# Kernel tuning notes

Measured on AMD Instinct MI355X. Metric: run time of the kernel, lower is better.

Reference implementation:

```python
"""Hybrid bidirectional encoder layer: parallel RG-LRU and MLA branches merged by gates, then a squared-ReLU MLP.

For each layer:
  h = x + W_out( g_A * P_A(RGLRU_branch(n)) + g_B * P_B(MLA_branch(n)) ),  n = RMSNorm(x)
  x = h + W_down( relu(RMSNorm(h) W_up)^2 )
The result passes through one final RMSNorm.

The same parameter arrays are applied to two request groups:
  x_prompt (BATCH, SEQ, D_MODEL)         -> y_prompt (BATCH, SEQ, D_MODEL)
  x_sample (DEC_BATCH, DEC_SEQ, D_MODEL) -> y_sample (DEC_BATCH, DEC_SEQ, D_MODEL)
All weights carry a leading DEPTH axis.
"""
import jax, jax.numpy as jnp
from jax import lax

D_MODEL = 4096
BATCH = 1
SEQ = 8192
DEPTH = 1
DEC_BATCH = 8
DEC_SEQ = 2048

LRU_WIDTH = D_MODEL
LRU_HEADS = 16
LRU_BLOCK = LRU_WIDTH // LRU_HEADS
CONV_WIDTH = 4
CONV_LEFT = 2
LRU_C = 8.0
MLA_HEADS = 32
Q_LORA = 1024
KV_LORA = 512
QK_NOPE = 128
QK_ROPE = 64
V_HEAD = 128
QK_HEAD = QK_NOPE + QK_ROPE
MLA_WIDTH = MLA_HEADS * V_HEAD
ROPE_THETA = 10000.0
Q_BLOCK = 128
D_FF = 4 * D_MODEL
N_BRANCH = 2
EPS = 1e-6
IN_COLS = 2 * LRU_WIDTH + Q_LORA + KV_LORA + QK_ROPE + N_BRANCH * D_MODEL
IN_SPLITS = (LRU_WIDTH,
             2 * LRU_WIDTH,
             2 * LRU_WIDTH + Q_LORA,
             2 * LRU_WIDTH + Q_LORA + KV_LORA,
             2 * LRU_WIDTH + Q_LORA + KV_LORA + QK_ROPE)


def rmsnorm(x, g):
    xf = x.astype(jnp.float32)
    y = xf * lax.rsqrt(jnp.mean(jnp.square(xf), axis=-1, keepdims=True) + EPS)
    return (y * g.astype(jnp.float32)).astype(x.dtype)


def rope_tables(seq):
    inv = 1.0 / (ROPE_THETA ** (jnp.arange(0, QK_ROPE, 2, dtype=jnp.float32) / QK_ROPE))
    ang = jnp.arange(seq, dtype=jnp.float32)[:, None] * inv[None, :]
    return jnp.cos(ang), jnp.sin(ang)


def apply_rope(x, cos, sin):
    xf = x.astype(jnp.float32)
    x1, x2 = xf[..., :QK_ROPE // 2], xf[..., QK_ROPE // 2:]
    return jnp.concatenate([x1 * cos - x2 * sin, x1 * sin + x2 * cos], axis=-1).astype(x.dtype)


def centred_depthwise_conv(x, w, b):
    s = x.shape[1]
    xp = jnp.pad(x, ((0, 0), (CONV_LEFT, CONV_WIDTH - 1 - CONV_LEFT), (0, 0)))
    out = b
    for k in range(CONV_WIDTH):
        out = out + xp[:, k:k + s] * w[k]
    return out


def block_diag_linear(x, w, b):
    xb = x.reshape(x.shape[:-1] + (LRU_HEADS, LRU_BLOCK))
    y = jnp.einsum('bshi,hij->bshj', xb, w) + b
    return y.reshape(x.shape)


def rglru_scan(x, w_a, b_a, w_x, b_x, lam, reverse):
    r = jax.nn.sigmoid(block_diag_linear(x, w_a, b_a).astype(jnp.float32))
    i = jax.nn.sigmoid(block_diag_linear(x, w_x, b_x).astype(jnp.float32))
    log_a = -LRU_C * r * jax.nn.softplus(-lam.astype(jnp.float32))
    a = jnp.exp(log_a)
    u = jnp.sqrt(-jnp.expm1(2.0 * log_a)) * (i * x.astype(jnp.float32))

    def combine(left, right):
        a1, b1 = left
        a2, b2 = right
        return a1 * a2, a2 * b1 + b2

    _, h = lax.associative_scan(combine, (a, u), reverse=reverse, axis=1)
    return h


def mla_attention(q_nope, q_pe, k_nope, k_pe, v):
    b, s, h, _ = q_nope.shape
    nb = s // Q_BLOCK
    scale = QK_HEAD ** -0.5

    def to_blocks(t):
        return jnp.moveaxis(t.reshape((b, nb, Q_BLOCK) + t.shape[2:]), 1, 0)

    def one_block(args):
        qn, qp = args
        sc = (jnp.einsum('bqhd,bkhd->bhqk', qn, k_nope, preferred_element_type=jnp.float32)
              + jnp.einsum('bqhr,bkr->bhqk', qp, k_pe, preferred_element_type=jnp.float32)) * scale
        p = jax.nn.softmax(sc, axis=-1).astype(v.dtype)
        return jnp.einsum('bhqk,bkhd->bqhd', p, v)

    o = lax.map(one_block, (to_blocks(q_nope), to_blocks(q_pe)))
    return jnp.moveaxis(o, 0, 1).reshape(b, s, h * V_HEAD)


def hybrid_mixer(xn, w_in, conv_w, conv_b, lru_wa, lru_ba, lru_wx, lru_bx, lru_lam,
                 q_norm, w_q_up, kv_norm, w_kv_up, w_lru_proj, w_mla_proj, w_out):
    b, s, _ = xn.shape
    dt = xn.dtype
    z = xn @ w_in
    x_lru, y_lru, c_q, c_kv, k_rope, gate_logits = jnp.split(z, IN_SPLITS, axis=-1)

    xc = centred_depthwise_conv(x_lru, conv_w, conv_b)
    h = (rglru_scan(xc, lru_wa[0], lru_ba[0], lru_wx[0], lru_bx[0], lru_lam[0], False)
         + rglru_scan(xc, lru_wa[1], lru_ba[1], lru_wx[1], lru_bx[1], lru_lam[1], True))
    o_lru = (h.astype(dt) * jax.nn.gelu(y_lru)) @ w_lru_proj

    cos, sin = rope_tables(s)
    q = (rmsnorm(c_q, q_norm) @ w_q_up).reshape(b, s, MLA_HEADS, QK_HEAD)
    q_nope = q[..., :QK_NOPE]
    q_pe = apply_rope(q[..., QK_NOPE:], cos[None, :, None, :], sin[None, :, None, :])
    kv = (rmsnorm(c_kv, kv_norm) @ w_kv_up).reshape(b, s, MLA_HEADS, QK_NOPE + V_HEAD)
    k_nope = kv[..., :QK_NOPE]
    v = kv[..., QK_NOPE:]
    k_pe = apply_rope(k_rope, cos[None], sin[None])
    o_mla = mla_attention(q_nope, q_pe, k_nope, k_pe, v) @ w_mla_proj

    g = jax.nn.sigmoid(gate_logits.astype(jnp.float32))
    g_a, g_b = g[..., :D_MODEL], g[..., D_MODEL:]
    merged = (g_a * o_lru.astype(jnp.float32) + g_b * o_mla.astype(jnp.float32)).astype(dt)
    return merged @ w_out


def trunk(x, norm1, w_in, conv_w, conv_b, lru_wa, lru_ba, lru_wx, lru_bx, lru_lam,
          q_norm, w_q_up, kv_norm, w_kv_up, w_lru_proj, w_mla_proj, w_out,
          norm2, w_up, w_down, norm_f):
    for l in range(DEPTH):
        x = x + hybrid_mixer(rmsnorm(x, norm1[l]), w_in[l], conv_w[l], conv_b[l],
                             lru_wa[l], lru_ba[l], lru_wx[l], lru_bx[l], lru_lam[l],
                             q_norm[l], w_q_up[l], kv_norm[l], w_kv_up[l],
                             w_lru_proj[l], w_mla_proj[l], w_out[l])
        u = jnp.square(jax.nn.relu(rmsnorm(x, norm2[l]) @ w_up[l]))
        x = x + u @ w_down[l]
    return rmsnorm(x, norm_f)


def setup_inputs(seed: int = 0) -> dict:
    key = jax.random.key(seed)
    ks = jax.random.split(key, 24)
    f32 = jnp.float32

    def nrm(k, shape, fan_in):
        return jax.random.normal(k, shape, f32) * (fan_in ** -0.5)

    def gain(k, shape):
        return 1.0 + 0.01 * jax.random.normal(k, shape, f32)

    def bias(k, shape):
        return 0.01 * jax.random.normal(k, shape, f32)

    u = jax.random.uniform(ks[10], (DEPTH, 2, LRU_WIDTH), f32, 0.9, 0.999)
    s = u ** (1.0 / LRU_C)
    lru_lam = jnp.log(s) - jnp.log1p(-s)

    return {
        "x_prompt": jax.random.normal(ks[0], (BATCH, SEQ, D_MODEL), f32),
        "x_sample": jax.random.normal(ks[1], (DEC_BATCH, DEC_SEQ, D_MODEL), f32),
        "norm1": gain(ks[2], (DEPTH, D_MODEL)),
        "w_in": nrm(ks[3], (DEPTH, D_MODEL, IN_COLS), D_MODEL),
        "conv_w": nrm(ks[4], (DEPTH, CONV_WIDTH, LRU_WIDTH), CONV_WIDTH),
        "conv_b": bias(ks[5], (DEPTH, LRU_WIDTH)),
        "lru_wa": nrm(ks[6], (DEPTH, 2, LRU_HEADS, LRU_BLOCK, LRU_BLOCK), LRU_BLOCK),
        "lru_ba": bias(ks[7], (DEPTH, 2, LRU_HEADS, LRU_BLOCK)),
        "lru_wx": nrm(ks[8], (DEPTH, 2, LRU_HEADS, LRU_BLOCK, LRU_BLOCK), LRU_BLOCK),
        "lru_bx": bias(ks[9], (DEPTH, 2, LRU_HEADS, LRU_BLOCK)),
        "lru_lam": lru_lam,
        "q_norm": gain(ks[11], (DEPTH, Q_LORA)),
        "w_q_up": nrm(ks[12], (DEPTH, Q_LORA, MLA_HEADS * QK_HEAD), Q_LORA),
        "kv_norm": gain(ks[13], (DEPTH, KV_LORA)),
        "w_kv_up": nrm(ks[14], (DEPTH, KV_LORA, MLA_HEADS * (QK_NOPE + V_HEAD)), KV_LORA),
        "w_lru_proj": nrm(ks[15], (DEPTH, LRU_WIDTH, D_MODEL), LRU_WIDTH),
        "w_mla_proj": nrm(ks[16], (DEPTH, MLA_WIDTH, D_MODEL), MLA_WIDTH),
        "w_out": nrm(ks[17], (DEPTH, D_MODEL, D_MODEL), D_MODEL),
        "norm2": gain(ks[18], (DEPTH, D_MODEL)),
        "w_up": nrm(ks[19], (DEPTH, D_MODEL, D_FF), D_MODEL),
        "w_down": nrm(ks[20], (DEPTH, D_FF, D_MODEL), D_FF),
        "norm_f": gain(ks[21], (D_MODEL,)),
    }


def reference(x_prompt, x_sample, norm1, w_in, conv_w, conv_b, lru_wa, lru_ba, lru_wx, lru_bx,
              lru_lam, q_norm, w_q_up, kv_norm, w_kv_up, w_lru_proj, w_mla_proj, w_out,
              norm2, w_up, w_down, norm_f):
    y_prompt = trunk(x_prompt, norm1, w_in, conv_w, conv_b, lru_wa, lru_ba, lru_wx, lru_bx,
                     lru_lam, q_norm, w_q_up, kv_norm, w_kv_up, w_lru_proj, w_mla_proj, w_out,
                     norm2, w_up, w_down, norm_f)
    y_sample = trunk(x_sample, norm1, w_in, conv_w, conv_b, lru_wa, lru_ba, lru_wx, lru_bx,
                     lru_lam, q_norm, w_q_up, kv_norm, w_kv_up, w_lru_proj, w_mla_proj, w_out,
                     norm2, w_up, w_down, norm_f)
    return (y_prompt, y_sample)
```

## Files before the change

kernel.hip:

```cpp
#include <hip/hip_runtime.h>
#include <cstdio>
#include <cstdint>

#ifndef MK_N_LAUNCHES
#define MK_N_LAUNCHES 0
#endif
#ifndef NAIVE_GEMM
#define NAIVE_GEMM 0
#endif

#define GAS __attribute__((address_space(1)))
#define LAS __attribute__((address_space(3)))
typedef unsigned short bf16_t;
typedef short bf16x8 __attribute__((ext_vector_type(8)));
typedef short s16x4 __attribute__((ext_vector_type(4)));
typedef float f32x2 __attribute__((ext_vector_type(2)));
typedef float f32x4 __attribute__((ext_vector_type(4)));
typedef float f32x16 __attribute__((ext_vector_type(16)));
typedef unsigned u32x2 __attribute__((ext_vector_type(2)));
typedef unsigned u32x4 __attribute__((ext_vector_type(4)));

__device__ __forceinline__ unsigned cvt_pk_bf16(float lo, float hi) { unsigned r; asm volatile("v_cvt_pk_bf16_f32 %0, %1, %2" : "=v"(r) : "v"(lo), "v"(hi)); return r; }
__device__ __forceinline__ unsigned pk4_fp8(float a, float b, float c, float d) { unsigned w;
    asm("v_cvt_pk_fp8_f32 %0, %1, %2" : "=v"(w) : "v"(a), "v"(b)); asm("v_cvt_pk_fp8_f32 %0, %1, %2 op_sel:[0,0,1]" : "+v"(w) : "v"(c), "v"(d)); return w; }
// ... 34 lines not shown
constexpr size_t WS_WIN = WS_WDN + 128 * MiB;
constexpr size_t WS_XN8 = WS_WIN + 78 * MiB;
constexpr size_t WS_WG = WS_XN8 + 64 * MiB;
constexpr size_t WS_WQ = WS_WG + 8 * MiB;
constexpr size_t WS_WKV = WS_WQ + 12 * MiB;
constexpr size_t WS_WLP = WS_WKV + 8 * MiB;
constexpr size_t WS_WMP = WS_WLP + 32 * MiB;
constexpr size_t WS_WO = WS_WMP + 32 * MiB;
constexpr size_t WS_XN = WS_WO + 32 * MiB;
constexpr size_t WS_Z = WS_XN + 64 * MiB;
constexpr size_t WS_XC = WS_Z + 284 * MiB;
constexpr size_t WS_CQN = WS_XC + 64 * MiB;
constexpr size_t WS_CKVN = WS_CQN + 16 * MiB;
constexpr size_t WS_KPE = WS_CKVN + 8 * MiB;
constexpr size_t WS_SUM = WS_KPE + 1 * MiB;
constexpr size_t WS_G = WS_SUM + 4 * MiB;
constexpr size_t WS_Q = WS_G + 256 * MiB;
constexpr size_t WS_O = WS_Q + 96 * MiB;
constexpr size_t WS_END = WS_O + 64 * MiB;
constexpr size_t WS_N2ALL = WS_WIN;
constexpr size_t WS_HALL = WS_N2ALL + 192 * MiB;
constexpr size_t WS_N2I8 = WS_HALL + 768 * MiB;
static_assert(WS_N2I8 + 96 * MiB <= WS_END, "MLP-stage overlay");

constexpr int CW_TMO = 0, CW_CODE = 1, CW_DIAG = 2, CW_BAR = 4096;

namespace pg8 {
constexpr int BM = 256, BK = 64, HALF = 128, HTB = HALF * BK * 2, STAGE_BYTES = 8 * HTB, NXCD = 8, WGM = 8;
__host__ __device__ __forceinline__ int lds_byte(int r, int c) { const int st = (r >> 4) * 2 + (c >> 5), rr = r & 15, cc = c & 31, ob = rr * 64 + cc * 2; return st * 1024 + (ob ^ (((ob >> 9) & 1) << 5)); }
__host__ __device__ __forceinline__ void stage_rc(int b, int& R, int& C) { const int st = b / 1024, sb = b % 1024, swz = sb ^ (((sb >> 9) & 1) << 5); R = (st >> 1) * 16 + swz / 64; C = (st & 1) * 32 + (swz % 64) / 2; }
__host__ __device__ __forceinline__ int perm32(int rho) { const int n = rho >> 4, i = rho & 15; return 8 * (i >> 2) + 4 * n + (i & 3); }

struct Unit { int pm, pn; };
struct Gemm { const bf16_t* A; const bf16_t* Bt; int M, N, K, lda, ldb, a_pn_shift, a_pn_stride; int a_gp; size_t a_gs; };

struct StaticOrder {
    int nM, nN, nwg, G, c;
    __host__ __device__ void init(int M, int N, int G_, int c_) { nM = M / BM; nN = N / BM; nwg = nM * nN; G = G_; c = c_; }
    __host__ __device__ bool next(int i, Unit& u) const {
        const long L = (long)i * G + c; if (L >= nwg) return false;
        int wgid = (int)L; { const int q = nwg / NXCD, r = nwg % NXCD, xcd = wgid % NXCD, off = wgid / NXCD; wgid = (xcd < r ? xcd * (q + 1) : r * (q + 1) + (xcd - r) * q) + off; }
        const int nig = WGM * nN, gid = wgid / nig, fm = gid * WGM, gsz = (nM - fm) < WGM ? (nM - fm) : WGM;
        u.pm = fm + ((wgid % nig) % gsz); u.pn = (wgid % nig) / gsz; return true;
    }
};

__device__ __forceinline__ u32x4 pack8(const f32x4 v0, const f32x4 v1) { u32x4 w; w.x = cvt_pk_bf16(v0[0], v0[1]); w.y = cvt_pk_bf16(v0[2], v0[3]); w.z = cvt_pk_bf16(v1[0], v1[1]); w.w = cvt_pk_bf16(v1[2], v1[3]); return w; }
__device__ __forceinline__ void unpack8(const u32x4 w, f32x4& v0, f32x4& v1) { v0 = (f32x4){bf_lo(w.x), bf_hi(w.x), bf_lo(w.y), bf_hi(w.y)}; v1 = (f32x4){bf_lo(w.z), bf_hi(w.z), bf_lo(w.w), bf_hi(w.w)}; }

struct EpiZ {
    static constexpr bool PERM = true;
    bf16_t* O; int ldc; int pn_off; float scale;
    __device__ __forceinline__ void operator()(const f32x4 (&acc)[2][2][4][2], const Unit& u, int wr, int wc, int fr, int fq) const {
        const int pn = u.pn + pn_off;
        const int row0 = u.pm * BM + wr * 64 + fr, col0 = pn * BM + wc * 32 + 8 * fq;
        const int act = (pn >= 16 && pn < 32) ? 1 : (pn >= 39 ? 2 : 0);
#pragma unroll
        for (int ai = 0; ai < 2; ++ai)
#pragma unroll
            for (int m = 0; m < 4; ++m) { bf16_t* rowp = O + (size_t)(row0 + ai * HALF + m * 16) * ldc + col0;
#pragma unroll
                for (int bj = 0; bj < 2; ++bj) { f32x4 v0 = acc[ai][bj][m][0] * scale, v1 = acc[ai][bj][m][1] * scale;
                    if (act == 1) {
#pragma unroll
                        for (int j = 0; j < 4; ++j) { v0[j] = gelu_tanh(v0[j]); v1[j] = gelu_tanh(v1[j]); } }
                    else if (act == 2) {
#pragma unroll
                        for (int j = 0; j < 4; ++j) { v0[j] = fast_sigmoid(v0[j]); v1[j] = fast_sigmoid(v1[j]); } }
                    *(u32x4*)(rowp + bj * HALF) = pack8(v0, v1); } }
    }
};
template <int ACT> struct EpiBf16 {
    static constexpr bool PERM = true;
    bf16_t* O; int ldc; float scale; const float* rs2 = nullptr;
    __device__ __forceinline__ void operator()(const f32x4 (&acc)[2][2][4][2], const Unit& u, int wr, int wc, int fr, int fq) const {
        const int row0 = u.pm * BM + wr * 64 + fr, col0 = u.pn * BM + wc * 32 + 8 * fq;
        float rr[2][4];
#pragma unroll
        for (int ai = 0; ai < 2; ++ai)
#pragma unroll
            for (int m = 0; m < 4; ++m) rr[ai][m] = rs2 ? rs2[row0 + ai * HALF + m * 16] : 1.0f;
#pragma unroll
        for (int ai = 0; ai < 2; ++ai)
#pragma unroll
            for (int m = 0; m < 4; ++m) { bf16_t* rowp = O + (size_t)(row0 + ai * HALF + m * 16) * ldc + col0;
#pragma unroll
                for (int bj = 0; bj < 2; ++bj) { f32x4 v0 = acc[ai][bj][m][0] * scale, v1 = acc[ai][bj][m][1] * scale;
                    if (ACT == 1) {
#pragma unroll
                        for (int j = 0; j < 4; ++j) { const float a = fmaxf(v0[j], 0.f), b = fmaxf(v1[j], 0.f); v0[j] = a * a; v1[j] = b * b; }
                        if (rs2) { v0 = v0 * rr[ai][m]; v1 = v1 * rr[ai][m]; } }
                    *(u32x4*)(rowp + bj * HALF) = pack8(v0, v1); } }
    }
};
struct EpiLru {
    static constexpr bool PERM = true;
    bf16_t* G; const bf16_t* XC; const float* gbias; const float* sp8l2;
    f32x2* SUM; LAS f32x2* xch;
    template <int MB> static __device__ __forceinline__ void stage(float& A, float& H, bool mine_first) {
        const float pA = __builtin_bit_cast(float, __builtin_amdgcn_ds_swizzle(__builtin_bit_cast(int, A), (MB << 10) | 0x1f));
        const float pH = __builtin_bit_cast(float, __builtin_amdgcn_ds_swizzle(__builtin_bit_cast(int, H), (MB << 10) | 0x1f));
        H = mine_first ? __builtin_fmaf(pA, H, pH) : __builtin_fmaf(A, pH, H); A *= pA;
    }
    __device__ __forceinline__ void operator()(const f32x4 (&acc)[2][2][4][2], const Unit& u, int wr, int wc, int fr, int fq) const {
        const int hb = u.pn >> 2, dir = (u.pn >> 1) & 1, half = u.pn & 1, j0 = half * 128 + wc * 32 + 8 * fq, row0 = u.pm * BM + wr * 64 + 4 * fr;
        const float* bp = gbias + hb * 1024 + (2 * dir) * 256 + j0;
        const f32x4 br0 = *(const f32x4*)(bp), br1 = *(const f32x4*)(bp + 4), bi0 = *(const f32x4*)(bp + 256), bi1 = *(const f32x4*)(bp + 260);
        const f32x4 sp0 = *(const f32x4*)(sp8l2 + dir * 4096 + hb * 256 + j0), sp1 = *(const f32x4*)(sp8l2 + dir * 4096 + hb * 256 + j0 + 4);
        const bool fwd = dir == 0;
        const bool f1 = ((fr & 1) == 0) == fwd, f2 = ((fr & 2) == 0) == fwd, f4 = ((fr & 4) == 0) == fwd, f8 = ((fr & 8) == 0) == fwd;
        float Ar[2][8], Hr[2][8];
#pragma unroll
        for (int ai = 0; ai < 2; ++ai) {
#pragma unroll
            for (int m = 0; m < 4; ++m) { const size_t row = (size_t)(row0 + ai * HALF + m);
                f32x4 x0, x1; unpack8(*(const u32x4*)(XC + row * 4096 + hb * 256 + j0), x0, x1);
                f32x4 l0, l1, u0, u1; float As[8], Hs[8];
#pragma unroll
                for (int e = 0; e < 4; ++e) {
                    { const float r = fast_sigmoid(acc[ai][0][m][0][e] + br0[e]), i = fast_sigmoid(acc[ai][1][m][0][e] + bi0[e]); const float la = -r * sp0[e], a = __builtin_amdgcn_exp2f(la);
                      l0[e] = la; u0[e] = __builtin_amdgcn_sqrtf(__builtin_fmaf(-a, a, 1.0f)) * i * x0[e]; As[e] = a; Hs[e] = u0[e]; }
                    { const float r = fast_sigmoid(acc[ai][0][m][1][e] + br1[e]), i = fast_sigmoid(acc[ai][1][m][1][e] + bi1[e]); const float la = -r * sp1[e], a = __builtin_amdgcn_exp2f(la);
                      l1[e] = la; u1[e] = __builtin_amdgcn_sqrtf(__builtin_fmaf(-a, a, 1.0f)) * i * x1[e]; As[4 + e] = a; Hs[4 + e] = u1[e]; } }
                bf16_t* gp = G + row * 16384 + hb * 1024 + (2 * dir) * 256 + j0;
// ... 146 lines not shown
    asm volatile("" : "+v"(tid), "+s"(lda), "+s"(ldb));
    const int wid = __builtin_amdgcn_readfirstlane(tid >> 6), lane = tid & 63, wr = wid >> 2, wc = wid & 3, fr = lane & 15, fq = lane >> 4;
    const int K = g.K, nt = K / BK;
    unsigned voffA[2], voffB[2];
#pragma unroll
    for (int i = 0; i < 2; ++i) { int R, C; stage_rc(tid * 16 + i * 8192, R, C); const int Rb = Epi::PERM ? ((R & ~31) + perm32(R & 31)) : R;
        const int Ra = APERM ? ((R & ~63) + 4 * (R & 15) + ((R >> 4) & 3)) : R;
        voffA[i] = (unsigned)(Ra * lda + C) * 2u; voffB[i] = (unsigned)(Rb * ldb + C) * 2u; }
    const size_t kstep = (size_t)(BK * 2);
    const size_t hstepA = (size_t)HALF * lda * 2, hstepB = (size_t)HALF * ldb * 2;
    const size_t tstepA = 2 * hstepA, tstepB = 2 * hstepB;
    const unsigned ldsw = (unsigned)wid * 1024u;
    const int aoff = lds_byte(wr * 64 + fr, fq * 8), boff = lds_byte(wc * 32 + fr, fq * 8);
#define PG8_SA(b, h) (((b) * 2 + (h)) * HTB)
#define PG8_SB(b, h) ((4 + (b) * 2 + (h)) * HTB)
#define PG8_STAGE(bufoff, gbase, voff) do { _Pragma("unroll") for (int _i = 0; _i < 2; ++_i) \
        __builtin_amdgcn_global_load_lds((const unsigned*)((const char*)(gbase) + (voff)[_i]), (LAS unsigned*)(lds + (bufoff) + ldsw + _i * 8192), 16, 0, 0); } while (0)
#define PG8_LDA(dst, b, h) do { _Pragma("unroll") for (int m = 0; m < 4; ++m) _Pragma("unroll") for (int k = 0; k < 2; ++k) dst[m][k] = *(const LAS bf16x8*)(lds + PG8_SA(b, h) + aoff + m * 2048 + k * 1024); } while (0)
#define PG8_LDB(dst, b, h) do { _Pragma("unroll") for (int n = 0; n < 2; ++n) _Pragma("unroll") for (int k = 0; k < 2; ++k) dst[n][k] = *(const LAS bf16x8*)(lds + PG8_SB(b, h) + boff + n * 2048 + k * 1024); } while (0)
#define PG8_MMA(ai, bj, At, Bt) do { __builtin_amdgcn_s_setprio(1); _Pragma("unroll") for (int m = 0; m < 4; ++m) _Pragma("unroll") for (int n = 0; n < 2; ++n) { \
        if constexpr (F8) { typedef int v8i_ __attribute__((ext_vector_type(8))); typedef int v4i_ __attribute__((ext_vector_type(4))); \
            const v4i_ b0_ = __builtin_bit_cast(v4i_, Bt[n][0]), b1_ = __builtin_bit_cast(v4i_, Bt[n][1]), a0_ = __builtin_bit_cast(v4i_, At[m][0]), a1_ = __builtin_bit_cast(v4i_, At[m][1]); \
            const v8i_ bb_ = __builtin_shufflevector(b0_, b1_, 0, 1, 2, 3, 4, 5, 6, 7), aa_ = __builtin_shufflevector(a0_, a1_, 0, 1, 2, 3, 4, 5, 6, 7); \
            asm volatile("v_mfma_f32_16x16x128_f8f6f4 %0, %1, %2, %0" : "+v"(acc[ai][bj][m][n]) : "v"(bb_), "v"(aa_)); (void)f8scale_; } \
        else if constexpr (I8) { typedef int v4i_ __attribute__((ext_vector_type(4))); v4i_ c_ = __builtin_bit_cast(v4i_, acc[ai][bj][m][n]); \
            _Pragma("unroll") for (int k = 0; k < 2; ++k) c_ = __builtin_amdgcn_mfma_i32_16x16x64_i8(__builtin_bit_cast(v4i_, Bt[n][k]), __builtin_bit_cast(v4i_, At[m][k]), c_, 0, 0, 0); \
            acc[ai][bj][m][n] = __builtin_bit_cast(f32x4, c_); } \
        else { _Pragma("unroll") for (int k = 0; k < 2; ++k) acc[ai][bj][m][n] = __builtin_amdgcn_mfma_f32_16x16x32_bf16(Bt[n][k], At[m][k], acc[ai][bj][m][n], 0, 0, 0); } } \
        __builtin_amdgcn_s_setprio(0); } while (0)
#define PG8_WAIT_V(n) asm volatile("s_waitcnt vmcnt(" #n ")" ::: "memory")
#define PG8_WAIT_L(n) asm volatile("s_waitcnt lgkmcnt(" #n ")" ::: "memory")
#define PG8_BAR __builtin_amdgcn_s_barrier()
#define PG8_SCHED __builtin_amdgcn_sched_barrier(0)
#define PG8_ABASE(u) ((const char*)g.A + (g.a_gp ? (size_t)((u).pm / g.a_gp) * g.a_gs + (size_t)((u).pm % g.a_gp) * tstepA : (size_t)(u).pm * tstepA) + (size_t)((u).pn >> g.a_pn_shift) * (size_t)g.a_pn_stride * 2)
    Unit cur, nxt; int ui = 0;
    if (!S.next(0, cur)) return;
    int f8scale_ = 0x7f7f7f7f; asm volatile("" : "+v"(f8scale_));
    f32x4 acc[2][2][4][2];
#pragma unroll
    for (int a = 0; a < 2; ++a)
#pragma unroll
        for (int b = 0; b < 2; ++b)
#pragma unroll
            for (int m = 0; m < 4; ++m)
#pragma unroll
                for (int n = 0; n < 2; ++n) acc[a][b][m][n] = (f32x4){0.f, 0.f, 0.f, 0.f};
    bf16x8 At[4][2], B0[2][2], B1[2][2];
    const char* cA = PG8_ABASE(cur); const char* cB = (const char*)g.Bt + (size_t)cur.pn * tstepB;
    if constexpr (SP2) {
        PG8_STAGE(PG8_SB(0, 0), cB, voffB); PG8_STAGE(PG8_SB(0, 1), cB + hstepB, voffB); PG8_STAGE(PG8_SA(0, 0), cA, voffA); PG8_STAGE(PG8_SA(0, 1), cA + hstepA, voffA);
        if (wr == 1) PG8_BAR;
        PG8_WAIT_V(2); PG8_BAR;
        PG8_STAGE(PG8_SB(1, 0), cB + kstep, voffB); PG8_STAGE(PG8_SA(1, 0), cA + kstep, voffA); PG8_STAGE(PG8_SB(1, 1), cB + hstepB + kstep, voffB);
        PG8_WAIT_V(6); PG8_BAR;
    } else {
        PG8_STAGE(PG8_SB(0, 0), cB, voffB); PG8_STAGE(PG8_SA(0, 0), cA, voffA); PG8_STAGE(PG8_SB(0, 1), cB + hstepB, voffB); PG8_STAGE(PG8_SA(0, 1), cA + hstepA, voffA);
        if (wr == 1) PG8_BAR;
        PG8_WAIT_V(4); PG8_BAR;
        PG8_STAGE(PG8_SB(1, 0), cB + kstep, voffB); PG8_STAGE(PG8_SA(1, 0), cA + kstep, voffA); PG8_STAGE(PG8_SB(1, 1), cB + hstepB + kstep, voffB);
        PG8_WAIT_V(6); PG8_BAR;
    }
    for (;;) {
        const bool has_next = S.next(ui + 1, nxt);
        const char* nA = has_next ? PG8_ABASE(nxt) : cA; const char* nB = has_next ? (const char*)g.Bt + (size_t)nxt.pn * tstepB : cB;
#pragma unroll 1
        for (int t = 0; t < nt; t += 2) {
            const bool last = (t == nt - 2);
// ... 376 lines not shown
            __builtin_amdgcn_fence(__ATOMIC_ACQUIRE, "agent");
            asm volatile("s_waitcnt vmcnt(0)" ::: "memory");
        }
    }
    __syncthreads();
}

struct Args {
    const float* x_prompt; const float* x_sample; const float* norm1; const float* w_in; const float* conv_w; const float* conv_b;
    const float* lru_wa; const float* lru_ba; const float* lru_wx; const float* lru_bx; const float* lru_lam;
    const float* q_norm; const float* w_q_up; const float* kv_norm; const float* w_kv_up; const float* w_lru_proj; const float* w_mla_proj; const float* w_out;
    const float* norm2; const float* w_up; const float* w_down; const float* norm_f;
    float* out; unsigned char* ws; int ph_lo, ph_hi, li, pad;
};

__device__ __forceinline__ float wave_sum(float v) {
    v += __builtin_bit_cast(float, __builtin_amdgcn_ds_swizzle(__builtin_bit_cast(int, v), (1 << 10) | 0x1f));
    v += __builtin_bit_cast(float, __builtin_amdgcn_ds_swizzle(__builtin_bit_cast(int, v), (2 << 10) | 0x1f));
    v += __builtin_bit_cast(float, __builtin_amdgcn_ds_swizzle(__builtin_bit_cast(int, v), (4 << 10) | 0x1f));
    v += __builtin_bit_cast(float, __builtin_amdgcn_ds_swizzle(__builtin_bit_cast(int, v), (8 << 10) | 0x1f));
    v += __builtin_bit_cast(float, __builtin_amdgcn_ds_swizzle(__builtin_bit_cast(int, v), (16 << 10) | 0x1f));
    { const auto rr = __builtin_amdgcn_permlane32_swap(__float_as_uint(v), __float_as_uint(v), false, false); v = __uint_as_float(rr[0]) + __uint_as_float(rr[1]); }
    return v;
}
__device__ __forceinline__ float wave_max(float v) {
    v = fmaxf(v, __builtin_bit_cast(float, __builtin_amdgcn_ds_swizzle(__builtin_bit_cast(int, v), (1 << 10) | 0x1f)));
    v = fmaxf(v, __builtin_bit_cast(float, __builtin_amdgcn_ds_swizzle(__builtin_bit_cast(int, v), (2 << 10) | 0x1f)));
    v = fmaxf(v, __builtin_bit_cast(float, __builtin_amdgcn_ds_swizzle(__builtin_bit_cast(int, v), (4 << 10) | 0x1f)));
    v = fmaxf(v, __builtin_bit_cast(float, __builtin_amdgcn_ds_swizzle(__builtin_bit_cast(int, v), (8 << 10) | 0x1f)));
    v = fmaxf(v, __builtin_bit_cast(float, __builtin_amdgcn_ds_swizzle(__builtin_bit_cast(int, v), (16 << 10) | 0x1f)));
    { const auto rr = __builtin_amdgcn_permlane32_swap(__float_as_uint(v), __float_as_uint(v), false, false); v = fmaxf(__uint_as_float(rr[0]), __uint_as_float(rr[1])); }
    return v;
}
__device__ __forceinline__ void transpose_item(const float* W, int ldw, int k0, int n0, bf16_t* WT, int ldt, int drow0, LAS float* scr, int lane, const float* kgain = nullptr) {
#pragma unroll 8
    for (int i = 0; i < 32; ++i) { const int kk = 2 * i + (lane >> 5); const float w_ = W[(size_t)(k0 + kk) * ldw + n0 + (lane & 31)]; scr[kk * 33 + (lane & 31)] = kgain ? w_ * kgain[k0 + kk] : w_; }
    LDS_WAIT(); asm volatile("" ::: "memory");
    const int c = lane & 7;
#pragma unroll
    for (int j = 0; j < 4; ++j) { const int n = (lane >> 3) + 8 * j; const LAS float* s = scr + (8 * c) * 33 + n;
        u32x4 o; o.x = cvt_pk_bf16(s[0 * 33], s[1 * 33]); o.y = cvt_pk_bf16(s[2 * 33], s[3 * 33]); o.z = cvt_pk_bf16(s[4 * 33], s[5 * 33]); o.w = cvt_pk_bf16(s[6 * 33], s[7 * 33]);
        *(u32x4*)(WT + (size_t)(drow0 + n) * ldt + k0 + 8 * c) = o; }
    LDS_WAIT(); asm volatile("" ::: "memory");
}
template <bool I8 = false> __device__ __forceinline__ void transpose_item_f8(const float* W, int ldw, int k0, int n0, unsigned char* WT, int ldt, int drow0, float mul, LAS float* scr, int lane) {
    float v_[32];
#pragma unroll
    for (int i = 0; i < 32; ++i) { const int kk = 2 * i + (lane >> 5); v_[i] = W[(size_t)(k0 + kk) * ldw + n0 + (lane & 31)]; }
#pragma unroll
    for (int i = 0; i < 32; ++i) { const int kk = 2 * i + (lane >> 5); scr[kk * 33 + (lane & 31)] = v_[i]; }
    LDS_WAIT(); asm volatile("" ::: "memory");
    const int c = lane & 7;
#pragma unroll
    for (int j = 0; j < 4; ++j) { const int n = (lane >> 3) + 8 * j; const LAS float* s = scr + (8 * c) * 33 + n;
        u32x2 o; if constexpr (I8) { o.x = pk4_i8(s[0 * 33], s[1 * 33], s[2 * 33], s[3 * 33], mul); o.y = pk4_i8(s[4 * 33], s[5 * 33], s[6 * 33], s[7 * 33], mul); }
        else { o.x = pk4_fp8(s[0 * 33] * mul, s[1 * 33] * mul, s[2 * 33] * mul, s[3 * 33] * mul); o.y = pk4_fp8(s[4 * 33] * mul, s[5 * 33] * mul, s[6 * 33] * mul, s[7 * 33] * mul); }
        *(u32x2*)(WT + (size_t)(drow0 + n) * ldt + k0 + 8 * c) = o; }
    LDS_WAIT(); asm volatile("" ::: "memory");
}
__device__ __forceinline__ void fwht64(float (&v)[64]) {
#pragma unroll
    for (int s_ = 1; s_ < 64; s_ <<= 1)
#pragma unroll
        for (int i = 0; i < 64; ++i) if ((i & s_) == 0) { const float a = v[i], b = v[i | s_]; v[i] = a + b; v[i | s_] = a - b; }
#pragma unroll
    for (int i = 0; i < 64; ++i) v[i] *= 0.125f;
}
__device__ __forceinline__ void transpose_item_h64_i8(const float* W, int ldw, int k0, int n0, unsigned char* WT, int ldt, int drow0, float qs, LAS float* scr, int lane) {
    float v_[32];
// ... 40 lines not shown
#pragma unroll
    for (int j = 0; j < 4; ++j) { const int n = (lane >> 3) + 8 * j; const LAS float* s = scr + (8 * c) * 33 + n;
        u32x2 o; o.x = pk4_i8(s[0 * 33], s[1 * 33], s[2 * 33], s[3 * 33], qs); o.y = pk4_i8(s[4 * 33], s[5 * 33], s[6 * 33], s[7 * 33], qs);
        *(u32x2*)(WT + (size_t)(drow0 + n) * ldt + k0 + 8 * c) = o; }
    LDS_WAIT(); asm volatile("" ::: "memory");
}
__device__ __forceinline__ void transpose_job(const float* W, int K, int N, bf16_t* WT, int r, LAS float* scr, int lane) {
    const int nblk = N / 32, kb = r / nblk, nb = r % nblk;
    transpose_item(W, N, 64 * kb, 32 * nb, WT, K, 32 * nb, scr, lane);
}

__device__ __forceinline__ void rms_row_to_bf16(const float* xrow, const float* g, bf16_t* orow, int lane, unsigned char* o8row = nullptr) {
    const f32x4* xr = (const f32x4*)xrow + lane; const f32x4* gr = (const f32x4*)g + lane;
    f32x4 v[16]; float s = 0.f;
#pragma unroll
    for (int j = 0; j < 16; ++j) { v[j] = xr[64 * j]; s += (v[j].x * v[j].x + v[j].y * v[j].y) + (v[j].z * v[j].z + v[j].w * v[j].w); }
    const float rstd = 1.0f / sqrtf(wave_sum(s) * (1.f / D) + EPS);
    u32x2* o8 = (u32x2*)orow + lane;
#pragma unroll
    for (int j = 0; j < 16; ++j) { const f32x4 gg = gr[64 * j]; const f32x4 y = v[j] * rstd * gg;
        if (orow) { u32x2 w; w.x = cvt_pk_bf16(y.x, y.y); w.y = cvt_pk_bf16(y.z, y.w); o8[64 * j] = w; }
        if (o8row) ((unsigned*)o8row)[lane + 64 * j] = pk4_i8(y.x, y.y, y.z, y.w, XN_QS); }
}
__device__ __forceinline__ void rms_row_inplace_f32(float* xrow, const float* g, int lane) {
    f32x4* xr = (f32x4*)xrow + lane; const f32x4* gr = (const f32x4*)g + lane;
    f32x4 v[16]; float s = 0.f;
#pragma unroll
    for (int j = 0; j < 16; ++j) { v[j] = xr[64 * j]; s += (v[j].x * v[j].x + v[j].y * v[j].y) + (v[j].z * v[j].z + v[j].w * v[j].w); }
    const float rstd = 1.0f / sqrtf(wave_sum(s) * (1.f / D) + EPS);
#pragma unroll
    for (int j = 0; j < 16; ++j) { const f32x4 gg = gr[64 * j]; xr[64 * j] = v[j] * rstd * gg; }
}

__device__ __forceinline__ void rms_row_from_bf16(const bf16_t* xrow, const float* g, bf16_t* obf, unsigned char* o8, float* of32, int lane, float* rs2out = nullptr) {
    f32x4 v[16]; float s = 0.f;
#pragma unroll
    for (int j = 0; j < 8; ++j) { pg8::unpack8(*(const u32x4*)(xrow + (lane + 64 * j) * 8), v[2 * j], v[2 * j + 1]); }
#pragma unroll
    for (int j = 0; j < 16; ++j) s += (v[j].x * v[j].x + v[j].y * v[j].y) + (v[j].z * v[j].z + v[j].w * v[j].w);
    const float rstd = 1.0f / sqrtf(wave_sum(s) * (1.f / D) + EPS);
    if (rs2out && lane == 0) *rs2out = rstd * rstd;
#pragma unroll
    for (int j = 0; j < 8; ++j) { const int c = (lane + 64 * j) * 8; const f32x4 y0 = v[2 * j] * rstd * *(const f32x4*)(g + c), y1 = v[2 * j + 1] * rstd * *(const f32x4*)(g + c + 4);
        if (obf) *(u32x4*)(obf + c) = pg8::pack8(y0, y1);
        if (o8) *(u32x2*)(o8 + c) = (u32x2){pk4_i8(y0.x, y0.y, y0.z, y0.w, XN_QS), pk4_i8(y1.x, y1.y, y1.z, y1.w, XN_QS)};
        if (of32) { *(f32x4*)(of32 + c) = y0; *(f32x4*)(of32 + c + 4) = y1; } }
}
__device__ __forceinline__ void lru_gate(float lr, float li, float x, float sp8l2, float& la2, float& u) {
    const float r = fast_sigmoid(lr), i = fast_sigmoid(li);
    la2 = -r * sp8l2;
    const float a = __builtin_amdgcn_exp2f(la2);
    const float m = sqrtf(fmaxf(1.0f - a * a, 0.f));
    u = m * i * x;
}
constexpr int TB_SP8 = 0, TB_GBIAS = 2 * D, TB_NORM1 = TB_GBIAS + NG, TB_NORM2 = TB_NORM1 + D, TB_NORMF = TB_NORM2 + D, TB_CONVW = TB_NORMF + D, TB_CONVB = TB_CONVW + 4 * D,
              TB_QNORM = TB_CONVB + D, TB_KVNORM = TB_QNORM + 1024, TB_END = TB_KVNORM + 512;
static_assert(TB_END * 4 <= (int)MiB, "TAB region");
#ifndef PHMASK
#define PHMASK 0xffffu
#endif
#define EN(b) ((PHMASK >> (b)) & 1u)
#define CAS __attribute__((address_space(4)))
#define PHASE_BEGIN() int tid; asm volatile("v_mbcnt_lo_u32_b32 %0, -1, 0\n\tv_mbcnt_hi_u32_b32 %0, -1, %0" : "=v"(tid)); tid += wave0 * 64;     \
    const CAS Args* kp = (const CAS Args*)__builtin_amdgcn_kernarg_segment_ptr(); int G = G0, bx = bx0, vcu = vcu0; \
    asm volatile("" : "+v"(tid), "+s"(kp), "+s"(G), "+s"(bx), "+s"(vcu)); unsigned char* ws = kp->ws; const int NGW = G * NWAVES; (void)NGW; (void)bx; \
    const int lane = tid & 63, wave = __builtin_amdgcn_readfirstlane(tid >> 6), gw = vcu * NWAVES + wave; (void)lane; (void)wave; (void)gw; \
    float* TAB = (float*)(ws + WS_TAB); (void)TAB

__global__ void __launch_bounds__(NWAVES * 64, 2) fwd(Args args) {
    extern __shared__ __attribute__((aligned(16))) unsigned char lds_raw[];
    LAS unsigned char* lds = (LAS unsigned char*)lds_raw;
    volatile LAS unsigned* MISC = (volatile LAS unsigned*)(lds + MISC_OFF);
    const int wave0 = __builtin_amdgcn_readfirstlane((int)threadIdx.x >> 6);
    const int G0 = gridDim.x, bx0 = blockIdx.x;
// ... 4 lines not shown
    XcdBarrier bar; bar.bar = (unsigned*)(ctl + CW_BAR) + args.li * XCD_BAR_WORDS; bar.x = 0; bar.st = nullptr;
    if (MK_N_LAUNCHES == 0) bar = xcd_barrier_post((unsigned*)(ctl + CW_BAR) + args.li * XCD_BAR_WORDS, MISC + 8);
    const int lo = args.ph_lo, hi = args.ph_hi;
#define IN(k) (lo <= (k) && (k) < hi)
#define SEAM(k) do { if ((k) + 1 < hi) { if (MK_N_LAUNCHES == 0) xcd_barrier(bar, tid); } } while (0)

    if (EN(0) && IN(0)) {
        PHASE_BEGIN();
        bf16_t* WIN_T = (bf16_t*)(ws + WS_WIN); bf16_t* WG_T = (bf16_t*)(ws + WS_WG);
        LAS float* scr = (LAS float*)(lds + RING_OFF + wave * 16384);
        constexpr int I_IN = (D / 64) * (IN_COLS / 32);
        constexpr int I_G = 64 * 32;
        constexpr int I_Q = (1024 / 64) * (NQ / 32);
        constexpr int I_KV = (512 / 64) * (NKV / 32);
        constexpr int I_SQ = (D / 64) * (D / 32);
        constexpr int I_UP = (D / 64) * (DFF / 32);
        constexpr int I_DN = (DFF / 64) * (D / 32);
        constexpr int NITEMS = I_IN + I_G + I_Q + I_KV + 3 * I_SQ + I_UP + I_DN;
        for (int it = gw; it < NITEMS; it += NGW) {
            int r = it;
            if (r < I_IN) { const int nblk = IN_COLS / 32, kb = r / nblk, nb = r % nblk, n0 = 32 * nb;
                transpose_item_f8<true>(kp->w_in, IN_COLS, 64 * kb, n0, (unsigned char*)WIN_T, D, n0 < SRC_GATE ? n0 : n0 + 192, WIN_QS, scr, lane);
                continue; } r -= I_IN;
            if (r < I_G) { const int mat = r >> 5, sub = r & 31, kb = sub >> 3, nb = sub & 7;
                const int isx = mat & 1, hb = (mat >> 1) & 15, dir = mat >> 5; const float* W = (isx ? kp->lru_wx : kp->lru_wa) + (size_t)(dir * 16 + hb) * 65536;
                transpose_item(W, 256, 64 * kb, 32 * nb, WG_T, 256, (hb * 4 + dir * 2 + (nb >> 2)) * 256 + isx * 128 + (nb & 3) * 32, scr, lane); continue; } r -= I_G;
            if (r < I_Q) { const int nblk = NQ / 32, kb = r / nblk, nb = r % nblk; transpose_item_f8(kp->w_q_up, NQ, 64 * kb, 32 * nb, (unsigned char*)(ws + WS_WQ), 1024, 32 * nb, 64.0f, scr, lane); continue; } r -= I_Q;
            if (r < I_KV) { const int nblk = NKV / 32, kb = r / nblk, nb = r % nblk; transpose_item_f8(kp->w_kv_up, NKV, 64 * kb, 32 * nb, (unsigned char*)(ws + WS_WKV), 512, 32 * nb, 64.0f, scr, lane); continue; } r -= I_KV;
            if (r < I_SQ) { const int nblk = D / 32, kb = r / nblk, nb = r % nblk; transpose_item_h64_i8(kp->w_lru_proj, D, 64 * kb, 32 * nb, (unsigned char*)(ws + WS_WLP), D, 32 * nb, WSQ_QS, scr, lane); continue; } r -= I_SQ;
            if (r < I_SQ) { const int nblk = D / 32, kb = r / nblk, nb = r % nblk; transpose_item_f8(kp->w_mla_proj, D, 64 * kb, 32 * nb, (unsigned char*)(ws + WS_WMP), D, 32 * nb, 64.0f, scr, lane); continue; } r -= I_SQ;
            if (r < I_SQ) { const int nblk = D / 32, kb = r / nblk, nb = r % nblk; transpose_item_h32_i8(kp->w_out, D, 64 * kb, 32 * nb, (unsigned char*)(ws + WS_WO), D, 32 * nb, WSQ_QS, scr, lane); continue; } r -= I_SQ;
            if (r < I_UP) { const int nblk = DFF / 32, kb = r / nblk, nb = r % nblk, n0 = 32 * nb;
                if (n0 < NUP8) transpose_item_f8<true>(kp->w_up, DFF, 64 * kb, n0, (unsigned char*)(ws + WS_WUP), D, n0, WSQ_QS, scr, lane);
                else transpose_item(kp->w_up, DFF, 64 * kb, n0, (bf16_t*)(ws + WS_WUPB), D, n0 - NUP8, scr, lane, kp->norm2);
                continue; } r -= I_UP;
            transpose_job(kp->w_down, DFF, D, (bf16_t*)(ws + WS_WDN), r, scr, lane);
        }
        const int gt = vcu * (NWAVES * 64) + tid, NGT = G * NWAVES * 64;
        for (int i = gt; i < 192 * D / 16; i += NGT) *(u32x4*)(ws + WS_WIN + (size_t)SRC_GATE * D + (size_t)i * 16) = (u32x4){0u, 0u, 0u, 0u};
        f32x2* ROPE = (f32x2*)(ws + WS_ROPE);
        for (int i = gt; i < SEQ_P * 32; i += NGT) { const int pos = i >> 5, k = i & 31;
            const float inv = 1.0f / powf(10000.0f, (float)k * (1.0f / 32.0f)); const float ang = (float)pos * inv;
            const double rev = (double)ang * 0.15915494309189535; const float fr = (float)(rev - __builtin_rint(rev));
            ROPE[i] = (f32x2){__builtin_amdgcn_cosf(fr), __builtin_amdgcn_sinf(fr)}; }
        for (int i = gt; i < 2 * D; i += NGT) { const float lam = kp->lru_lam[i]; TAB[TB_SP8 + i] = 8.0f * 1.4426950408889634f * log1pf(expf(-lam)); }
        for (int i = gt; i < NG; i += NGT) { const int hb = i >> 10, gate = (i >> 8) & 3, j = i & 255, dir = gate >> 1, isx = gate & 1;
            TAB[TB_GBIAS + i] = (isx ? kp->lru_bx : kp->lru_ba)[(dir * 16 + hb) * 256 + j]; }
        for (int i = gt; i < D; i += NGT) { TAB[TB_NORM1 + i] = kp->norm1[i]; TAB[TB_NORM2 + i] = kp->norm2[i]; TAB[TB_NORMF + i] = kp->norm_f[i]; TAB[TB_CONVB + i] = kp->conv_b[i]; }
        for (int i = gt; i < 4 * D; i += NGT) TAB[TB_CONVW + i] = kp->conv_w[i];
        for (int i = gt; i < 1024; i += NGT) TAB[TB_QNORM + i] = kp->q_norm[i];
        for (int i = gt; i < 512; i += NGT) TAB[TB_KVNORM + i] = kp->kv_norm[i];
        { bf16_t* XN = (bf16_t*)(ws + WS_XN);
          for (int m = gw; m < MG; m += NGW) rms_row_to_bf16(kp->x_prompt + (size_t)m * D, kp->norm1, nullptr, lane, ws + WS_XN8 + (size_t)m * D); }
        SEAM(0);
    }

    for (int grp = 0; grp < NGROUP; ++grp) {
        const int pb = 1 + grp * 7;
        if (hi <= pb || lo >= pb + 7) continue;
        const int L = grp == 0 ? SEQ_P : SEQ_S;
#define XG() (grp == 0 ? kp->x_prompt : kp->x_sample + (size_t)(grp - 1) * MG * D)
#define OUTG() (kp->out + (size_t)grp * MG * D)
#define KVB() ((bf16_t*)OUTG())

        if (EN(2) && IN(pb + 0)) {
            PHASE_BEGIN();
            {
// ... 174 lines not shown
                      (u32x4){pk4_i8(v_[16 * j], v_[16 * j + 1], v_[16 * j + 2], v_[16 * j + 3], qs), pk4_i8(v_[16 * j + 4], v_[16 * j + 5], v_[16 * j + 6], v_[16 * j + 7], qs),
                              pk4_i8(v_[16 * j + 8], v_[16 * j + 9], v_[16 * j + 10], v_[16 * j + 11], qs), pk4_i8(v_[16 * j + 12], v_[16 * j + 13], v_[16 * j + 14], v_[16 * j + 15], qs)};
                  if (lane == 0) ROWS[m] = 1.0f / qs;
              } }
            SEAM(pb + 4);
        }
        if (EN(9) && IN(pb + 5)) {
            PHASE_BEGIN();
            {
              pg8::Gemm g{(bf16_t*)(ws + WS_O + 32 * MiB), (bf16_t*)(ws + WS_WLP), MG, D, D / 2, D / 2, D / 2, 0, 0}; pg8::StaticOrder S; S.init(MG, D, G, bx);
              pg8::EpiGate<false> E{(bf16_t*)(ws + WS_XC), D, (const bf16_t*)(ws + WS_Z) + ZC_GATE, NZ, nullptr, 0, 1.0f / WSQ_QS, 0.f, (const float*)(ws + WS_SUM)};
              pg8::gemm_phase<pg8::EpiGate<false>, pg8::StaticOrder, true, true, 2>(lds + RING_OFF, g, S, E, tid); }
            pg8::Gemm g{(bf16_t*)(ws + WS_O), (bf16_t*)(ws + WS_WMP), MG, D, D / 2, D / 2, D / 2, 0, 0}; pg8::StaticOrder S; S.init(MG, D, G, bx);
            pg8::EpiGate<true, true> E{(bf16_t*)(ws + WS_XN), D, (const bf16_t*)(ws + WS_Z) + ZC_GATE + D, NZ, (const bf16_t*)(ws + WS_XC), D, 1.0f / (64.0f * att::OSCALE), MERGED_QS, nullptr};
            pg8::gemm_phase<pg8::EpiGate<true, true>, pg8::StaticOrder, true, true, 1>(lds + RING_OFF, g, S, E, tid);
            SEAM(pb + 5);
        }
        if (EN(10) && IN(pb + 6)) {
            PHASE_BEGIN();
            pg8::Gemm g{(bf16_t*)(ws + WS_XN), (bf16_t*)(ws + WS_WO), MG, D, D / 2, D / 2, D / 2, 0, 0}; pg8::StaticOrder S; S.init(MG, D, G, bx);
            pg8::EpiResBf<false> E{XG(), 0, 0, (bf16_t*)OUTG(), 0, 0, D, 1.0f / (MERGED_QS * WSQ_QS)};
            pg8::gemm_phase<pg8::EpiResBf<false>, pg8::StaticOrder, true, true, 2>(lds + RING_OFF, g, S, E, tid);
            if (grp + 1 < NGROUP) {
                const float* xn_src = kp->x_sample + (size_t)grp * MG * D; bf16_t* XN = (bf16_t*)(ws + WS_XN);
                for (int m = gw; m < MG; m += NGW) rms_row_to_bf16(xn_src + (size_t)m * D, TAB + TB_NORM1, nullptr, lane, ws + WS_XN8 + (size_t)m * D);
            }
            SEAM(pb + 6);
        }
    }
    {
        constexpr int pm_ = 1 + NGROUP * 7;
        if (EN(11) && IN(pm_ + 0)) {
            PHASE_BEGIN();
            const bf16_t* hb = (const bf16_t*)kp->out; float* RS2 = (float*)(ws + WS_O);
            for (int m = gw; m < MTOT; m += NGW) rms_row_from_bf16(hb + (size_t)(m >> 13) * ((size_t)MG * D * 2) + (size_t)(m & (MG - 1)) * D, TAB + TB_NORM2, nullptr, ws + WS_N2I8 + (size_t)m * D, nullptr, lane, RS2 + m);
            SEAM(pm_ + 0);
        }
        if (EN(12) && IN(pm_ + 1)) {
            PHASE_BEGIN();
            {
              pg8::Gemm g{(bf16_t*)(ws + WS_N2I8), (bf16_t*)(ws + WS_WUP), MTOT, NUP8, D / 2, D / 2, D / 2, 0, 0}; pg8::StaticOrder S; S.init(MTOT, NUP8, G, bx);
              pg8::EpiBf16<1> E{(bf16_t*)(ws + WS_HALL), DFF, 1.0f / (XN_QS * WSQ_QS)};
              pg8::gemm_phase<pg8::EpiBf16<1>, pg8::StaticOrder, true, true, 2>(lds + RING_OFF, g, S, E, tid); }
            {
              pg8::Gemm g{(const bf16_t*)kp->out, (bf16_t*)(ws + WS_WUPB), MTOT, DFF - NUP8, D, D, D, 0, 0, MG / 256, (size_t)MG * D * 4}; pg8::StaticOrder S; S.init(MTOT, DFF - NUP8, G, bx);
              pg8::EpiBf16<1> E{(bf16_t*)(ws + WS_HALL) + NUP8, DFF, 1.0f, (const float*)(ws + WS_O)};
              pg8::gemm_phase<pg8::EpiBf16<1>, pg8::StaticOrder, true, true>(lds + RING_OFF, g, S, E, tid); }
            SEAM(pm_ + 1);
        }
        if (EN(13) && IN(pm_ + 2)) {
            PHASE_BEGIN();
            pg8::Gemm g{(bf16_t*)(ws + WS_HALL), (bf16_t*)(ws + WS_WDN), MTOT, D, DFF, DFF, DFF, 0, 0}; pg8::StaticOrder S; S.init(MTOT, D, G, bx);
            pg8::EpiResBf<true> E{kp->out, MG, (size_t)MG * D * 2, (bf16_t*)(ws + WS_N2ALL), 0, 0, D, 1.0f};
            pg8::gemm_phase<pg8::EpiResBf<true>, pg8::StaticOrder, true, true>(lds + RING_OFF, g, S, E, tid);
            SEAM(pm_ + 2);
        }
        if (EN(14) && IN(pm_ + 3)) {
            PHASE_BEGIN();
            float* og = kp->out; const bf16_t* X2 = (const bf16_t*)(ws + WS_N2ALL);
            for (int m = gw; m < MTOT; m += NGW) rms_row_from_bf16(X2 + (size_t)m * D, TAB + TB_NORMF, nullptr, nullptr, og + (size_t)m * D, lane);
            SEAM(pm_ + 3);
        }
    }
#undef IN
#undef SEAM
}

constexpr int NPHASES = 1 + NGROUP * 7 + 4;
extern "C" void kernel_launch(void* const* d_in, const int* in_sizes, int n_in, void* d_out, int out_size, void* d_ws, size_t ws_size, hipStream_t stream) {
    static int grid = 0;
    if (grid == 0) {
        if (n_in != 22 || out_size != MTOT * D || ws_size < WS_END) { fprintf(stderr, "kernel_launch: shape/workspace mismatch (n_in %d out %d ws %zu need %zu)\n", n_in, out_size, ws_size, (size_t)WS_END); grid = -1; return; }
        int dev = 0, cus = 0;
        if (hipGetDevice(&dev) != hipSuccess || hipDeviceGetAttribute(&cus, hipDeviceAttributeMultiprocessorCount, dev) != hipSuccess) { grid = -1; return; }
        if (hipFuncSetAttribute((const void*)fwd, hipFuncAttributeMaxDynamicSharedMemorySize, LDS_BYTES) != hipSuccess) { fprintf(stderr, "kernel_launch: hipFuncSetAttribute failed\n"); grid = -1; return; }
        int per_cu = 0;
        if (hipOccupancyMaxActiveBlocksPerMultiprocessor(&per_cu, (const void*)fwd, NWAVES * 64, LDS_BYTES) != hipSuccess || per_cu < 1) fprintf(stderr, "kernel_launch: occupancy query says %d\n", per_cu);
        (void)hipGetLastError();
        grid = cus;
    }
    if (grid < 0) return;
    (void)hipMemsetAsync((char*)d_ws + WS_CTL, 0, CTL_ZERO_BYTES, stream);
    Args a{};
    a.x_prompt = (const float*)d_in[0]; a.x_sample = (const float*)d_in[1]; a.norm1 = (const float*)d_in[2]; a.w_in = (const float*)d_in[3]; a.conv_w = (const float*)d_in[4]; a.conv_b = (const float*)d_in[5];
    a.lru_wa = (const float*)d_in[6]; a.lru_ba = (const float*)d_in[7]; a.lru_wx = (const float*)d_in[8]; a.lru_bx = (const float*)d_in[9]; a.lru_lam = (const float*)d_in[10];
// ... 22 lines not shown
```

Baseline: 10.49 ms.

## Materialize normalized bf16 MLP input and add shared tile order for down GEMM

Removes the trick that fed the raw residual into the bf16 up-projection GEMM with norm2 folded into the weights and rstd² applied in the epilogue. Instead it writes an explicit bf16 RMSNorm output alongside the fp8 one and uses it as the GEMM A operand. It also adds a 'shared16' static tile order for the down-projection GEMM: with 256 workgroups and 16 N tiles, each step covers a 16x16 block of tiles so concurrent workgroups share A and B tiles in cache. The cost is an extra bf16 write of the normalized activations, in exchange for simpler epilogues and better cache reuse in the down GEMM.

```diff
diff --git a/kernel.hip b/kernel.hip
--- a/kernel.hip
+++ b/kernel.hip
@@ -90,13 +90,16 @@
 __host__ __device__ __forceinline__ int perm32(int rho) { const int n = rho >> 4, i = rho & 15; return 8 * (i >> 2) + 4 * n + (i & 3); }
 
 struct Unit { int pm, pn; };
-struct Gemm { const bf16_t* A; const bf16_t* Bt; int M, N, K, lda, ldb, a_pn_shift, a_pn_stride; int a_gp; size_t a_gs; };
+struct Gemm { const bf16_t* A; const bf16_t* Bt; int M, N, K, lda, ldb, a_pn_shift, a_pn_stride; };
 
 struct StaticOrder {
-    int nM, nN, nwg, G, c;
-    __host__ __device__ void init(int M, int N, int G_, int c_) { nM = M / BM; nN = N / BM; nwg = nM * nN; G = G_; c = c_; }
+    int nM, nN, nwg, G, c, shared16;
+    __host__ __device__ void init(int M, int N, int G_, int c_, int shared16_ = 0) { nM = M / BM; nN = N / BM; nwg = nM * nN; G = G_; c = c_; shared16 = shared16_ && G_ == 256 && nN == 16 && nM % 16 == 0; }
     __host__ __device__ bool next(int i, Unit& u) const {
         const long L = (long)i * G + c; if (L >= nwg) return false;
+        if (shared16) {
+            const int x = c & 7, j = c >> 3;
+            u.pm = 16 * i + 8 * (x >> 2) + (j & 7); u.pn = 4 * (x & 3) + (j >> 3); return true; }
         int wgid = (int)L; { const int q = nwg / NXCD, r = nwg % NXCD, xcd = wgid % NXCD, off = wgid / NXCD; wgid = (xcd < r ? xcd * (q + 1) : r * (q + 1) + (xcd - r) * q) + off; }
         const int nig = WGM * nN, gid = wgid / nig, fm = gid * WGM, gsz = (nM - fm) < WGM ? (nM - fm) : WGM;
         u.pm = fm + ((wgid % nig) % gsz); u.pn = (wgid % nig) / gsz; return true;
@@ -130,14 +133,9 @@
 };
 template <int ACT> struct EpiBf16 {
     static constexpr bool PERM = true;
-    bf16_t* O; int ldc; float scale; const float* rs2 = nullptr;
+    bf16_t* O; int ldc; float scale;
     __device__ __forceinline__ void operator()(const f32x4 (&acc)[2][2][4][2], const Unit& u, int wr, int wc, int fr, int fq) const {
         const int row0 = u.pm * BM + wr * 64 + fr, col0 = u.pn * BM + wc * 32 + 8 * fq;
-        float rr[2][4];
-#pragma unroll
-        for (int ai = 0; ai < 2; ++ai)
-#pragma unroll
-            for (int m = 0; m < 4; ++m) rr[ai][m] = rs2 ? rs2[row0 + ai * HALF + m * 16] : 1.0f;
 #pragma unroll
         for (int ai = 0; ai < 2; ++ai)
 #pragma unroll
@@ -146,8 +144,7 @@
                 for (int bj = 0; bj < 2; ++bj) { f32x4 v0 = acc[ai][bj][m][0] * scale, v1 = acc[ai][bj][m][1] * scale;
                     if (ACT == 1) {
 #pragma unroll
-                        for (int j = 0; j < 4; ++j) { const float a = fmaxf(v0[j], 0.f), b = fmaxf(v1[j], 0.f); v0[j] = a * a; v1[j] = b * b; }
-                        if (rs2) { v0 = v0 * rr[ai][m]; v1 = v1 * rr[ai][m]; } }
+                        for (int j = 0; j < 4; ++j) { const float a = fmaxf(v0[j], 0.f), b = fmaxf(v1[j], 0.f); v0[j] = a * a; v1[j] = b * b; } }
                     *(u32x4*)(rowp + bj * HALF) = pack8(v0, v1); } }
     }
 };
@@ -360,7 +357,7 @@
 #define PG8_WAIT_L(n) asm volatile("s_waitcnt lgkmcnt(" #n ")" ::: "memory")
 #define PG8_BAR __builtin_amdgcn_s_barrier()
 #define PG8_SCHED __builtin_amdgcn_sched_barrier(0)
-#define PG8_ABASE(u) ((const char*)g.A + (g.a_gp ? (size_t)((u).pm / g.a_gp) * g.a_gs + (size_t)((u).pm % g.a_gp) * tstepA : (size_t)(u).pm * tstepA) + (size_t)((u).pn >> g.a_pn_shift) * (size_t)g.a_pn_stride * 2)
+#define PG8_ABASE(u) ((const char*)g.A + (size_t)(u).pm * tstepA + (size_t)((u).pn >> g.a_pn_shift) * (size_t)g.a_pn_stride * 2)
     Unit cur, nxt; int ui = 0;
     if (!S.next(0, cur)) return;
     int f8scale_ = 0x7f7f7f7f; asm volatile("" : "+v"(f8scale_));
@@ -803,9 +800,9 @@
     { const auto rr = __builtin_amdgcn_permlane32_swap(__float_as_uint(v), __float_as_uint(v), false, false); v = fmaxf(__uint_as_float(rr[0]), __uint_as_float(rr[1])); }
     return v;
 }
-__device__ __forceinline__ void transpose_item(const float* W, int ldw, int k0, int n0, bf16_t* WT, int ldt, int drow0, LAS float* scr, int lane, const float* kgain = nullptr) {
+__device__ __forceinline__ void transpose_item(const float* W, int ldw, int k0, int n0, bf16_t* WT, int ldt, int drow0, LAS float* scr, int lane) {
 #pragma unroll 8
-    for (int i = 0; i < 32; ++i) { const int kk = 2 * i + (lane >> 5); const float w_ = W[(size_t)(k0 + kk) * ldw + n0 + (lane & 31)]; scr[kk * 33 + (lane & 31)] = kgain ? w_ * kgain[k0 + kk] : w_; }
+    for (int i = 0; i < 32; ++i) { const int kk = 2 * i + (lane >> 5); scr[kk * 33 + (lane & 31)] = W[(size_t)(k0 + kk) * ldw + n0 + (lane & 31)]; }
     LDS_WAIT(); asm volatile("" ::: "memory");
     const int c = lane & 7;
 #pragma unroll
@@ -912,14 +909,13 @@
     for (int j = 0; j < 16; ++j) { const f32x4 gg = gr[64 * j]; xr[64 * j] = v[j] * rstd * gg; }
 }
 
-__device__ __forceinline__ void rms_row_from_bf16(const bf16_t* xrow, const float* g, bf16_t* obf, unsigned char* o8, float* of32, int lane, float* rs2out = nullptr) {
+__device__ __forceinline__ void rms_row_from_bf16(const bf16_t* xrow, const float* g, bf16_t* obf, unsigned char* o8, float* of32, int lane) {
     f32x4 v[16]; float s = 0.f;
 #pragma unroll
     for (int j = 0; j < 8; ++j) { pg8::unpack8(*(const u32x4*)(xrow + (lane + 64 * j) * 8), v[2 * j], v[2 * j + 1]); }
 #pragma unroll
     for (int j = 0; j < 16; ++j) s += (v[j].x * v[j].x + v[j].y * v[j].y) + (v[j].z * v[j].z + v[j].w * v[j].w);
     const float rstd = 1.0f / sqrtf(wave_sum(s) * (1.f / D) + EPS);
-    if (rs2out && lane == 0) *rs2out = rstd * rstd;
 #pragma unroll
     for (int j = 0; j < 8; ++j) { const int c = (lane + 64 * j) * 8; const f32x4 y0 = v[2 * j] * rstd * *(const f32x4*)(g + c), y1 = v[2 * j + 1] * rstd * *(const f32x4*)(g + c + 4);
         if (obf) *(u32x4*)(obf + c) = pg8::pack8(y0, y1);
@@ -990,7 +986,7 @@
             if (r < I_SQ) { const int nblk = D / 32, kb = r / nblk, nb = r % nblk; transpose_item_h32_i8(kp->w_out, D, 64 * kb, 32 * nb, (unsigned char*)(ws + WS_WO), D, 32 * nb, WSQ_QS, scr, lane); continue; } r -= I_SQ;
             if (r < I_UP) { const int nblk = DFF / 32, kb = r / nblk, nb = r % nblk, n0 = 32 * nb;
                 if (n0 < NUP8) transpose_item_f8<true>(kp->w_up, DFF, 64 * kb, n0, (unsigned char*)(ws + WS_WUP), D, n0, WSQ_QS, scr, lane);
-                else transpose_item(kp->w_up, DFF, 64 * kb, n0, (bf16_t*)(ws + WS_WUPB), D, n0 - NUP8, scr, lane, kp->norm2);
+                else transpose_item(kp->w_up, DFF, 64 * kb, n0, (bf16_t*)(ws + WS_WUPB), D, n0 - NUP8, scr, lane);
                 continue; } r -= I_UP;
             transpose_job(kp->w_down, DFF, D, (bf16_t*)(ws + WS_WDN), r, scr, lane);
         }
@@ -1231,8 +1227,8 @@
         constexpr int pm_ = 1 + NGROUP * 7;
         if (EN(11) && IN(pm_ + 0)) {
             PHASE_BEGIN();
-            const bf16_t* hb = (const bf16_t*)kp->out; float* RS2 = (float*)(ws + WS_O);
-            for (int m = gw; m < MTOT; m += NGW) rms_row_from_bf16(hb + (size_t)(m >> 13) * ((size_t)MG * D * 2) + (size_t)(m & (MG - 1)) * D, TAB + TB_NORM2, nullptr, ws + WS_N2I8 + (size_t)m * D, nullptr, lane, RS2 + m);
+            const bf16_t* hb = (const bf16_t*)kp->out; bf16_t* N2 = (bf16_t*)(ws + WS_N2ALL);
+            for (int m = gw; m < MTOT; m += NGW) rms_row_from_bf16(hb + (size_t)(m >> 13) * ((size_t)MG * D * 2) + (size_t)(m & (MG - 1)) * D, TAB + TB_NORM2, N2 + (size_t)m * D, ws + WS_N2I8 + (size_t)m * D, nullptr, lane);
             SEAM(pm_ + 0);
         }
         if (EN(12) && IN(pm_ + 1)) {
@@ -1242,14 +1238,14 @@
               pg8::EpiBf16<1> E{(bf16_t*)(ws + WS_HALL), DFF, 1.0f / (XN_QS * WSQ_QS)};
               pg8::gemm_phase<pg8::EpiBf16<1>, pg8::StaticOrder, true, true, 2>(lds + RING_OFF, g, S, E, tid); }
             {
-              pg8::Gemm g{(const bf16_t*)kp->out, (bf16_t*)(ws + WS_WUPB), MTOT, DFF - NUP8, D, D, D, 0, 0, MG / 256, (size_t)MG * D * 4}; pg8::StaticOrder S; S.init(MTOT, DFF - NUP8, G, bx);
-              pg8::EpiBf16<1> E{(bf16_t*)(ws + WS_HALL) + NUP8, DFF, 1.0f, (const float*)(ws + WS_O)};
+              pg8::Gemm g{(bf16_t*)(ws + WS_N2ALL), (bf16_t*)(ws + WS_WUPB), MTOT, DFF - NUP8, D, D, D, 0, 0}; pg8::StaticOrder S; S.init(MTOT, DFF - NUP8, G, bx);
+              pg8::EpiBf16<1> E{(bf16_t*)(ws + WS_HALL) + NUP8, DFF, 1.0f};
               pg8::gemm_phase<pg8::EpiBf16<1>, pg8::StaticOrder, true, true>(lds + RING_OFF, g, S, E, tid); }
             SEAM(pm_ + 1);
         }
         if (EN(13) && IN(pm_ + 2)) {
             PHASE_BEGIN();
-            pg8::Gemm g{(bf16_t*)(ws + WS_HALL), (bf16_t*)(ws + WS_WDN), MTOT, D, DFF, DFF, DFF, 0, 0}; pg8::StaticOrder S; S.init(MTOT, D, G, bx);
+            pg8::Gemm g{(bf16_t*)(ws + WS_HALL), (bf16_t*)(ws + WS_WDN), MTOT, D, DFF, DFF, DFF, 0, 0}; pg8::StaticOrder S; S.init(MTOT, D, G, bx, 1);
             pg8::EpiResBf<true> E{kp->out, MG, (size_t)MG * D * 2, (bf16_t*)(ws + WS_N2ALL), 0, 0, D, 1.0f};
             pg8::gemm_phase<pg8::EpiResBf<true>, pg8::StaticOrder, true, true>(lds + RING_OFF, g, S, E, tid);
             SEAM(pm_ + 2);
```

Measured after the change: 10.38 ms. About the same (-1.1%).
